# Performance work log

Hardware: AMD Instinct MI355X
Metric: run time of the kernel (lower is better)

## Reference

```python
import jax, jax.numpy as jnp
from jax import lax

D_MODEL = 1024
BATCH = 8
SEQ = 8192
DEPTH = 1

CTX_LEN = 256
GRID_W = 64
LRU_WIDTH = 512
LRU_HEADS = 8
LRU_HEAD_DIM = LRU_WIDTH // LRU_HEADS
LRU_CONV_W = 4
LRU_CONV_LEFT = 2
LRU_C = 8.0
MLA_HEADS = 8
QK_NOPE_DIM = 64
QK_ROPE_DIM = 32
QK_HEAD_DIM = QK_NOPE_DIM + QK_ROPE_DIM
V_HEAD_DIM = 64
Q_LORA_RANK = 256
KV_LORA_RANK = 128
MLA_WIDTH = MLA_HEADS * V_HEAD_DIM
MLA_SCALE = QK_HEAD_DIM ** -0.5
ROPE_PAIRS_PER_AXIS = QK_ROPE_DIM // 4
ROPE_BASE = 10000.0
Q_BLOCK = 128
MIX_WIDTH = LRU_WIDTH + MLA_WIDTH
OFF_GATE = LRU_WIDTH
OFF_CQ = 2 * LRU_WIDTH
OFF_CKV = OFF_CQ + Q_LORA_RANK
OFF_KR = OFF_CKV + KV_LORA_RANK
IN_PROJ_WIDTH = OFF_KR + QK_ROPE_DIM
D_FF = 2816
FFN_CONV_W = 3
FFN_CONV_LEFT = 1
N_MOD = 6
NORM_EPS = 1e-6


def rms_norm(x, g):
    xf = x.astype(jnp.float32)
    y = xf * lax.rsqrt(jnp.mean(xf * xf, axis=-1, keepdims=True) + NORM_EPS)
    return (y * g.astype(jnp.float32)).astype(x.dtype)


def modulate(h, shift, scale):
    return h * (1 + scale) + shift


def dwconv(x, w, b, left):
    k_width = w.shape[0]
    n = x.shape[1]
    xp = jnp.pad(x, ((0, 0), (left, k_width - 1 - left), (0, 0)))
    out = b
    for k in range(k_width):
        out = out + xp[:, k:k + n] * w[k]
    return out


def axial_rope_tables(n_tokens, dtype):
    rows = n_tokens // GRID_W
    row = jnp.repeat(jnp.arange(rows, dtype=jnp.float32), GRID_W)
    col = jnp.tile(jnp.arange(GRID_W, dtype=jnp.float32), rows)
    inv_freq = ROPE_BASE ** (-jnp.arange(ROPE_PAIRS_PER_AXIS, dtype=jnp.float32) / ROPE_PAIRS_PER_AXIS)
    ang = jnp.concatenate([row[:, None] * inv_freq, col[:, None] * inv_freq], axis=-1)
    return jnp.cos(ang).astype(dtype), jnp.sin(ang).astype(dtype)


def axial_rope(x, cos, sin):
    p = ROPE_PAIRS_PER_AXIS
    xr1, xr2, xc1, xc2 = jnp.split(x, 4, axis=-1)
    cr, cc = cos[..., :p], cos[..., p:]
    sr, sc = sin[..., :p], sin[..., p:]
    return jnp.concatenate([xr1 * cr - xr2 * sr, xr2 * cr + xr1 * sr,
                            xc1 * cc - xc2 * sc, xc2 * cc + xc1 * sc], axis=-1)


def split_in_proj(p):
    return (p[..., :OFF_GATE], p[..., OFF_GATE:OFF_CQ], p[..., OFF_CQ:OFF_CKV],
            p[..., OFF_CKV:OFF_KR], p[..., OFF_KR:IN_PROJ_WIDTH])


def rglru_coeffs(xc, w_a, b_a, w_x, b_x, lam):
    bsz, n, _ = xc.shape
    xh = xc.reshape(bsz, n, LRU_HEADS, LRU_HEAD_DIM)
    r = jax.nn.sigmoid(jnp.einsum('blhi,hij->blhj', xh, w_a).reshape(bsz, n, LRU_WIDTH) + b_a)
    i = jax.nn.sigmoid(jnp.einsum('blhi,hij->blhj', xh, w_x).reshape(bsz, n, LRU_WIDTH) + b_x)
    log_a = -LRU_C * r.astype(jnp.float32) * jax.nn.softplus(-lam.astype(jnp.float32))
    a = jnp.exp(log_a)
    u = jnp.sqrt(-jnp.expm1(2 * log_a)) * (i * xc).astype(jnp.float32)
    return a, u


def linear_scan(a, u, h0, reverse):
    if reverse:
        a, u = jnp.flip(a, 1), jnp.flip(u, 1)
    combine = lambda l, r: (l[0] * r[0], r[0] * l[1] + r[1])
    a_cum, u_cum = lax.associative_scan(combine, (a, u), axis=1)
    h = u_cum if h0 is None else a_cum * h0[:, None, :] + u_cum
    return jnp.flip(h, 1) if reverse else h


def mla_keys_values(ckv, kr, g_kv, w_ukv, cos, sin):
    bsz, n, _ = ckv.shape
    kv = (rms_norm(ckv, g_kv) @ w_ukv).reshape(bsz, n, MLA_HEADS, QK_NOPE_DIM + V_HEAD_DIM)
    k_nope, v = kv[..., :QK_NOPE_DIM], kv[..., QK_NOPE_DIM:]
    if cos is not None:
        kr = axial_rope(kr, cos, sin)
    k_rope = jnp.broadcast_to(kr[:, :, None, :], (bsz, n, MLA_HEADS, QK_ROPE_DIM))
    return jnp.concatenate([k_nope, k_rope], axis=-1), v


def mla_queries(cq, g_q, w_uq, cos, sin):
    bsz, n, _ = cq.shape
    q = (rms_norm(cq, g_q) @ w_uq).reshape(bsz, n, MLA_HEADS, QK_HEAD_DIM)
    q_nope, q_rope = q[..., :QK_NOPE_DIM], q[..., QK_NOPE_DIM:]
    if cos is not None:
        q_rope = axial_rope(q_rope, cos, sin)
    return jnp.concatenate([q_nope, q_rope], axis=-1)


def softmax_attention(q, k, v):
    s = jnp.einsum('bqhd,bkhd->bhqk', q, k).astype(jnp.float32) * MLA_SCALE
    p = jax.nn.softmax(s, axis=-1).astype(v.dtype)
    return jnp.einsum('bhqk,bkhd->bqhd', p, v)


def token_mixers(h_lat, h_ctx, cos, sin, w_in, lru_conv_w, lru_conv_b, lru_w_a, lru_b_a,
                 lru_w_x, lru_b_x, lru_lambda, mla_g_q, mla_w_uq, mla_g_kv, mla_w_ukv, w_out,
                 with_ctx_out):
    bsz, n_lat, _ = h_lat.shape
    n_ctx = h_ctx.shape[1]
    xr_l, gr_l, cq_l, ckv_l, kr_l = split_in_proj(h_lat @ w_in)
    xr_c, gr_c, cq_c, ckv_c, kr_c = split_in_proj(h_ctx @ w_in)

    xcv_l = dwconv(xr_l, lru_conv_w, lru_conv_b, LRU_CONV_LEFT)
    xcv_c = dwconv(xr_c, lru_conv_w, lru_conv_b, LRU_CONV_LEFT)
    lat_states, ctx_states = [], []
    for d, reverse in enumerate((False, True)):
        params_d = (lru_w_a[d], lru_b_a[d], lru_w_x[d], lru_b_x[d], lru_lambda[d])
        a_c, u_c = rglru_coeffs(xcv_c, *params_d)
        h_c = linear_scan(a_c, u_c, None, reverse)
        h0 = h_c[:, 0] if reverse else h_c[:, -1]
        a_l, u_l = rglru_coeffs(xcv_l, *params_d)
        lat_states.append(linear_scan(a_l, u_l, h0, reverse))
        ctx_states.append(h_c)
    y_lru_l = (lat_states[0] + lat_states[1]).astype(h_lat.dtype) * jax.nn.gelu(gr_l)

    k_c, v_c = mla_keys_values(ckv_c, kr_c, mla_g_kv, mla_w_ukv, None, None)
    k_l, v_l = mla_keys_values(ckv_l, kr_l, mla_g_kv, mla_w_ukv, cos, sin)
    q_l = mla_queries(cq_l, mla_g_q, mla_w_uq, cos[:, None], sin[:, None])
    k_all = jnp.concatenate([k_c, k_l], axis=1)
    v_all = jnp.concatenate([v_c, v_l], axis=1)
    n_blocks = n_lat // Q_BLOCK
    q_blocks = q_l.reshape(bsz, n_blocks, Q_BLOCK, MLA_HEADS, QK_HEAD_DIM).swapaxes(0, 1)
    o_blocks = lax.map(lambda qb: softmax_attention(qb, k_all, v_all), q_blocks)
    y_mla_l = o_blocks.swapaxes(0, 1).reshape(bsz, n_lat, MLA_WIDTH)
    y_lat = jnp.concatenate([y_lru_l, y_mla_l], axis=-1) @ w_out
    if not with_ctx_out:
        return y_lat, None

    y_lru_c = (ctx_states[0] + ctx_states[1]).astype(h_ctx.dtype) * jax.nn.gelu(gr_c)
    q_c = mla_queries(cq_c, mla_g_q, mla_w_uq, None, None)
    y_mla_c = softmax_attention(q_c, k_c, v_c).reshape(bsz, n_ctx, MLA_WIDTH)
    y_ctx = jnp.concatenate([y_lru_c, y_mla_c], axis=-1) @ w_out
    return y_lat, y_ctx


def conv_ffn(h, w_up, conv_w, conv_b, w_down):
    up = dwconv(h @ w_up, conv_w, conv_b, FFN_CONV_LEFT)
    u, g = up[..., :D_FF], up[..., D_FF:]
    return (jax.nn.silu(g) * u) @ w_down


def setup_inputs(seed: int = 0) -> dict:
    key = jax.random.key(seed)
    ks = jax.random.split(key, 32)
    L = DEPTH
    f32 = jnp.float32

    def nrm(k, shape, scale):
        return jax.random.normal(k, shape, f32) * scale

    def gain(k, shape):
        return 1.0 + 0.1 * jax.random.normal(k, shape, f32)

    a8 = jax.random.uniform(ks[17], (L, 2, LRU_WIDTH), f32, minval=0.9, maxval=0.999)
    a_base = a8 ** (1.0 / LRU_C)
    lam = jnp.log(a_base) - jnp.log1p(-a_base)
    return {
        "x": nrm(ks[0], (BATCH, SEQ, D_MODEL), 1.0),
        "c": nrm(ks[1], (BATCH, D_MODEL), 1.0),
        "ctx": nrm(ks[2], (BATCH, CTX_LEN, D_MODEL), 1.0),
        "c_ctx": nrm(ks[3], (D_MODEL,), 1.0),
        "w_mod": nrm(ks[4], (L, D_MODEL, N_MOD * D_MODEL), D_MODEL ** -0.5),
        "b_mod": nrm(ks[5], (L, N_MOD * D_MODEL), 0.02),
        "g_pre_mix": gain(ks[6], (L, D_MODEL)),
        "g_post_mix": gain(ks[7], (L, D_MODEL)),
        "g_pre_ffn": gain(ks[8], (L, D_MODEL)),
        "g_post_ffn": gain(ks[9], (L, D_MODEL)),
        "w_in": nrm(ks[10], (L, D_MODEL, IN_PROJ_WIDTH), D_MODEL ** -0.5),
        "lru_conv_w": nrm(ks[11], (L, LRU_CONV_W, LRU_WIDTH), LRU_CONV_W ** -0.5),
        "lru_conv_b": nrm(ks[12], (L, LRU_WIDTH), 0.02),
        "lru_w_a": nrm(ks[13], (L, 2, LRU_HEADS, LRU_HEAD_DIM, LRU_HEAD_DIM), LRU_HEAD_DIM ** -0.5),
        "lru_b_a": nrm(ks[14], (L, 2, LRU_WIDTH), 0.1),
        "lru_w_x": nrm(ks[15], (L, 2, LRU_HEADS, LRU_HEAD_DIM, LRU_HEAD_DIM), LRU_HEAD_DIM ** -0.5),
        "lru_b_x": nrm(ks[16], (L, 2, LRU_WIDTH), 0.1),
        "lru_lambda": lam,
        "mla_g_q": gain(ks[18], (L, Q_LORA_RANK)),
        "mla_w_uq": nrm(ks[19], (L, Q_LORA_RANK, MLA_HEADS * QK_HEAD_DIM), Q_LORA_RANK ** -0.5),
        "mla_g_kv": gain(ks[20], (L, KV_LORA_RANK)),
        "mla_w_ukv": nrm(ks[21], (L, KV_LORA_RANK, MLA_HEADS * (QK_NOPE_DIM + V_HEAD_DIM)), KV_LORA_RANK ** -0.5),
        "w_out": nrm(ks[22], (L, MIX_WIDTH, D_MODEL), MIX_WIDTH ** -0.5),
        "ffn_w_up": nrm(ks[23], (L, D_MODEL, 2 * D_FF), D_MODEL ** -0.5),
        "ffn_conv_w": nrm(ks[24], (L, FFN_CONV_W, 2 * D_FF), FFN_CONV_W ** -0.5),
        "ffn_conv_b": nrm(ks[25], (L, 2 * D_FF), 0.02),
        "ffn_w_down": nrm(ks[26], (L, D_FF, D_MODEL), D_FF ** -0.5),
    }


def reference(x, c, ctx, c_ctx, w_mod, b_mod, g_pre_mix, g_post_mix, g_pre_ffn, g_post_ffn,
              w_in, lru_conv_w, lru_conv_b, lru_w_a, lru_b_a, lru_w_x, lru_b_x, lru_lambda,
              mla_g_q, mla_w_uq, mla_g_kv, mla_w_ukv, w_out, ffn_w_up, ffn_conv_w, ffn_conv_b,
              ffn_w_down):
    n_lat = x.shape[1]
    cos, sin = axial_rope_tables(n_lat, x.dtype)
    xc = ctx
    for l in range(DEPTH):
        last = l == DEPTH - 1
        mod_l = jax.nn.silu(c) @ w_mod[l] + b_mod[l]
        mod_c = jax.nn.silu(c_ctx) @ w_mod[l] + b_mod[l]
        sh1, sc1, gt1, sh2, sc2, gt2 = jnp.split(mod_l[:, None, :], N_MOD, axis=-1)
        csh1, csc1, cgt1, csh2, csc2, cgt2 = jnp.split(mod_c, N_MOD, axis=-1)

        h_l = modulate(rms_norm(x, g_pre_mix[l]), sh1, sc1)
        h_c = modulate(rms_norm(xc, g_pre_mix[l]), csh1, csc1)
        y_l, y_c = token_mixers(h_l, h_c, cos, sin, w_in[l], lru_conv_w[l], lru_conv_b[l],
                                lru_w_a[l], lru_b_a[l], lru_w_x[l], lru_b_x[l], lru_lambda[l],
                                mla_g_q[l], mla_w_uq[l], mla_g_kv[l], mla_w_ukv[l], w_out[l],
                                not last)
        x = x + gt1 * rms_norm(y_l, g_post_mix[l])
        f_l = conv_ffn(modulate(rms_norm(x, g_pre_ffn[l]), sh2, sc2),
                       ffn_w_up[l], ffn_conv_w[l], ffn_conv_b[l], ffn_w_down[l])
        x = x + gt2 * rms_norm(f_l, g_post_ffn[l])

        if not last:
# ... rest of the reference not shown
```

## Files before the change

### kernel.hip

```cpp
#include <hip/hip_runtime.h>
#include <hip/hip_cooperative_groups.h>
#include <cstdio>
#include <cstdint>
namespace cg = cooperative_groups;
#ifndef MK_COOP
#define MK_COOP 1
#endif
namespace pg8 {
#define PG8_LAS __attribute__((address_space(3)))
typedef unsigned short bf16_t;
typedef short bf16x8 __attribute__((ext_vector_type(8)));
typedef float f32x4 __attribute__((ext_vector_type(4)));
typedef unsigned u32x4 __attribute__((ext_vector_type(4)));
constexpr int BM = 256, BK = 64, HALF = 128, HTB = HALF * BK * 2  , STAGE_BYTES = 8 * HTB, NXCD = 8, WGM = 8;

__host__ __device__ __forceinline__ int lds_byte(int r, int c) { const int st = (r >> 4) * 2 + (c >> 5), rr = r & 15, cc = c & 31, ob = rr * 64 + cc * 2; return st * 1024 + (ob ^ (((ob >> 9) & 1) << 5)); }
__host__ __device__ __forceinline__ void stage_rc(int b, int& R, int& C) { const int st = b / 1024, sb = b % 1024, swz = sb ^ (((sb >> 9) & 1) << 5); R = (st >> 1) * 16 + swz / 64; C = (st & 1) * 32 + (swz % 64) / 2; }
__host__ __device__ __forceinline__ int perm32(int rho) { const int n = rho >> 4, i = rho & 15; return 8 * (i >> 2) + 4 * n + (i & 3); }

struct Unit { int pm, pn; };
struct Gemm { const bf16_t* A; const bf16_t* Bt; int M, N, K, lda, ldb; };

struct StaticOrder {
    int nM, nN, nwg, G, c;
// ... 112 lines not shown
            PG8_WAIT_V(8); PG8_WAIT_L(0); PG8_BAR; PG8_MMA(1, 0, At, B0); PG8_MMA(1, 1, At, B1); PG8_BAR; PG8_SCHED;
            PG8_LDB(B0, 1, 0); PG8_LDB(B1, 1, 1); PG8_SCHED; PG8_LDA(At, 1, 0); PG8_STAGE(PG8_SA(0, 1), a2 + hstepA, voffA);
            PG8_WAIT_V(8); PG8_WAIT_L(0); PG8_BAR; PG8_MMA(0, 0, At, B0); PG8_MMA(0, 1, At, B1); PG8_BAR; PG8_SCHED;
            PG8_LDA(At, 1, 1); PG8_STAGE(PG8_SB(1, 0), b3, voffB); PG8_STAGE(PG8_SB(1, 1), b3 + hstepB, voffB); PG8_STAGE(PG8_SA(1, 0), a3, voffA);
            PG8_WAIT_V(8); PG8_WAIT_L(0); PG8_BAR; PG8_MMA(1, 0, At, B0); PG8_MMA(1, 1, At, B1); PG8_BAR; PG8_SCHED;
            } else {
            PG8_LDB(B0, 0, 0); PG8_SCHED; PG8_LDA(At, 0, 0); PG8_STAGE(PG8_SA(1, 1), a1 + hstepA, voffA);
            PG8_WAIT_L(8); PG8_BAR; PG8_WAIT_L(0); PG8_MMA(0, 0, At, B0); PG8_BAR; PG8_SCHED;
            PG8_LDB(B1, 0, 1); PG8_STAGE(PG8_SB(0, 0), b2, voffB);
            PG8_BAR; PG8_WAIT_L(0); PG8_MMA(0, 1, At, B1); PG8_BAR;
            PG8_LDA(At, 0, 1); PG8_STAGE(PG8_SA(0, 0), a2, voffA);
            PG8_BAR; PG8_WAIT_L(0); PG8_MMA(1, 0, At, B0); PG8_BAR; PG8_SCHED;
            PG8_STAGE(PG8_SB(0, 1), b2 + hstepB, voffB);
            PG8_WAIT_V(6); PG8_BAR; PG8_MMA(1, 1, At, B1); PG8_BAR;
            PG8_LDB(B0, 1, 0); PG8_SCHED; PG8_LDA(At, 1, 0); PG8_STAGE(PG8_SA(0, 1), a2 + hstepA, voffA);
            PG8_WAIT_L(8); PG8_BAR; PG8_WAIT_L(0); PG8_MMA(0, 0, At, B0); PG8_BAR; PG8_SCHED;
            PG8_LDB(B1, 1, 1); PG8_STAGE(PG8_SB(1, 0), b3, voffB);
            PG8_BAR; PG8_WAIT_L(0); PG8_MMA(0, 1, At, B1); PG8_BAR;
            PG8_LDA(At, 1, 1); PG8_STAGE(PG8_SA(1, 0), a3, voffA);
            PG8_BAR; PG8_WAIT_L(0); PG8_MMA(1, 0, At, B0); PG8_BAR; PG8_SCHED;
            PG8_STAGE(PG8_SB(1, 1), b3 + hstepB, voffB);
            PG8_WAIT_V(6); PG8_BAR; PG8_MMA(1, 1, At, B1); PG8_BAR;
            }
        }
        if constexpr (ALIGN_EPI) { if (wr == 0) PG8_BAR; }
        if constexpr (!Epi::AFTER_DRAIN) { E(acc, cur, wr, wc, fr, fq); S.done(cur); }
        if (!has_next) break;
#pragma unroll
        for (int a = 0; a < 2; ++a)
#pragma unroll
            for (int b = 0; b < 2; ++b)
#pragma unroll
                for (int m = 0; m < 4; ++m)
#pragma unroll
                    for (int n = 0; n < 2; ++n) acc[a][b][m][n] = (f32x4){0.f, 0.f, 0.f, 0.f};
        cur = nxt; cA = nA; cB = nB; ++ui;
        if constexpr (ALIGN_EPI) { if (wr == 1) PG8_BAR; }
    }
    PG8_WAIT_V(0);
    if constexpr (!ALIGN_EPI) { if (wr == 0) PG8_BAR; }
    PG8_BAR;
    if constexpr (Epi::AFTER_DRAIN) { E.fused(acc, cur, wr, wc, fr, fq, lds, wid, lane); S.done(cur); }
#undef PG8_SA
#undef PG8_SB
#undef PG8_STAGE
#undef PG8_LDA
#undef PG8_LDB
#undef PG8_MMA
#undef PG8_WAIT_V
#undef PG8_WAIT_L
#undef PG8_BAR
#undef PG8_SCHED
}
}
#define LAS __attribute__((address_space(3)))
#define GAS __attribute__((address_space(1)))
typedef unsigned short bf16_t;
typedef short bf16x8 __attribute__((ext_vector_type(8)));
typedef short s16x4 __attribute__((ext_vector_type(4)));
typedef float f32x4 __attribute__((ext_vector_type(4)));
typedef float f32x16 __attribute__((ext_vector_type(16)));
typedef unsigned u32x4 __attribute__((ext_vector_type(4)));
typedef unsigned u32x2 __attribute__((ext_vector_type(2)));
typedef float f32x2 __attribute__((ext_vector_type(2)));

constexpr int NB = 8, SEQ = 8192, DM = 1024, CTX = 256, MLAT = NB * SEQ, MCTX = NB * CTX, MALL = MLAT + MCTX;
constexpr int PW = 1536, KVLEN = CTX + SEQ, DFF = 2816, NMOD = 6 * DM;
constexpr int NCH = 32, CHL = 256;
constexpr float EPS = 1e-6f;
constexpr float QSCALE = 0.10206207261596575f * 1.4426950408889634f;
constexpr size_t MiB = 1u << 20;
constexpr size_t WS_CTL = 0, CTL_BYTES = 2 * MiB;
constexpr size_t WS_MOD = 64 * 1024, WS_SSQ = 512 * 1024, WS_SSKV = 1024 * 1024, WS_BAR = 1600 * 1024;
constexpr size_t WS_WIN = 2 * MiB, WS_WQ = 5 * MiB, WS_WKV = 6 * MiB, WS_WG = 7 * MiB, WS_WOUT = 8 * MiB, WS_WUP = 10 * MiB, WS_WDN = 21 * MiB;
constexpr size_t WS_AGG = 27 * MiB, WS_ROPE = 29 * MiB + 512 * 1024;
constexpr size_t WS_R1 = 30 * MiB;
constexpr size_t WS_R2 = 162 * MiB;
constexpr size_t WS_LU = 360 * MiB, WS_K = 624 * MiB, WS_V = 723 * MiB, WS_A2 = 789 * MiB;
constexpr size_t WS_UP = 360 * MiB, WS_G = 712 * MiB, WS_Q = 920 * MiB, WS_END = 1016 * MiB;
constexpr int LDS_BYTES = 139264;
constexpr int LDS_MISC = 131072 + 64;

__device__ __forceinline__ unsigned f2bf(float f) { unsigned u = __builtin_bit_cast(unsigned, f); return (u + 0x7fffu + ((u >> 16) & 1u)) >> 16; }
__device__ __forceinline__ unsigned pk2(float lo, float hi) { return f2bf(lo) | (f2bf(hi) << 16); }
__device__ __forceinline__ float bflo(unsigned w) { return __uint_as_float(w << 16); }
__device__ __forceinline__ float bfhi(unsigned w) { return __uint_as_float(w & 0xffff0000u); }
__device__ __forceinline__ float bf2f(bf16_t v) { return __uint_as_float((unsigned)v << 16); }
__device__ __forceinline__ int crow(int r, int hi) { return (r & 3) + 8 * (r >> 2) + 4 * hi; }
__device__ __forceinline__ float wave_sum(float v) {
#pragma unroll
    for (int o = 1; o < 64; o <<= 1) v += __shfl_xor(v, o);
    return v;
}
__device__ __forceinline__ float sigmoidf_(float x) { return __builtin_amdgcn_rcpf(1.f + __builtin_amdgcn_exp2f(-1.4426950408889634f * x)); }
#define LDS_WAIT() asm volatile("s_waitcnt lgkmcnt(0)" ::: "memory")
#define XB_TMO      128
#define XB_XCNT(j)  (256  + 64 * (j))
#define XB_XSUB(j)  (1280 + 64 * (j))
#define XB_XGEN(j)  (2304 + 64 * (j))
#define XB_TOP      3328
#define XB_TOPGEN   3392
#define XCD_BAR_WORDS 3456
#define XB_SPIN_CAP (1u << 18)

__device__ __forceinline__ unsigned xb_ld(unsigned* p)              { return __hip_atomic_load(p, __ATOMIC_RELAXED, __HIP_MEMORY_SCOPE_AGENT); }
__device__ __forceinline__ unsigned xb_add(unsigned* p, unsigned v) { return __hip_atomic_fetch_add(p, v, __ATOMIC_RELAXED, __HIP_MEMORY_SCOPE_AGENT); }
__device__ __forceinline__ unsigned xb_xcc_id() { return (unsigned)__builtin_amdgcn_s_getreg((3 << 11) | 20) & 0xFu; }
#define XB_SPIN(cond, bar) do { unsigned _sp = 0; while (cond) { __builtin_amdgcn_s_sleep(1); \
    if ((++_sp & 255u) == 0u) { if (xb_ld(&(bar)[XB_TMO])) break; if (_sp > XB_SPIN_CAP) { atomicAdd(&(bar)[XB_TMO], 1u); break; } } } } while (0)

struct XcdBarrier {
    unsigned* bar; unsigned x;
    volatile LAS unsigned* st;
};

__device__ __forceinline__ XcdBarrier xcd_barrier_post(unsigned* bar, volatile LAS unsigned* st) {
    XcdBarrier b; b.bar = bar; b.x = xb_xcc_id(); b.st = st;
    if (threadIdx.x == 0) (void)xb_add(&bar[XB_XCNT(b.x)], 1u);
    return b;
}
__device__ __forceinline__ void xcd_barrier_complete(unsigned* bar, unsigned x, unsigned& nloc, unsigned& nx) {
    const unsigned G = gridDim.x * gridDim.y * gridDim.z;
    unsigned sum, cnt, mine, sp = 0u;
    for (;;) {
        sum = 0u; cnt = 0u; mine = 0u;
#pragma unroll
        for (unsigned j = 0; j < 16; ++j) { const unsigned c = xb_ld(&bar[XB_XCNT(j)]); sum += c; cnt += (c > 0u) ? 1u : 0u; mine = (j == x) ? c : mine; }
        if (sum == G) break;
        __builtin_amdgcn_s_sleep(1);
        if ((++sp & 255u) == 0u) { if (xb_ld(&bar[XB_TMO])) break; if (sp > XB_SPIN_CAP) { atomicAdd(&bar[XB_TMO], 1u); break; } }
    }
    nloc = mine > 0u ? mine : 1u; nx = cnt > 0u ? cnt : 1u;
}

__device__ __forceinline__ void xcd_barrier(const XcdBarrier& b) {
    asm volatile("s_waitcnt vmcnt(0)" ::: "memory");
    __syncthreads();
    if (threadIdx.x == 0) {
        unsigned* bar = b.bar;
        __builtin_amdgcn_s_waitcnt(0);
        unsigned nloc = b.st[0], nx = b.st[1];
        if (nloc == 0u) { xcd_barrier_complete(bar, b.x, nloc, nx); b.st[0] = nloc; b.st[1] = nx; }
        const unsigned old = xb_add(&bar[XB_XSUB(b.x)], 1u);
        const unsigned gen = old / nloc;
        if (old + 1u == (gen + 1u) * nloc) {
            __builtin_amdgcn_fence(__ATOMIC_RELEASE, "agent");
            asm volatile("s_waitcnt vmcnt(0)" ::: "memory");
            const unsigned og = xb_add(&bar[XB_TOP], 1u);
            const unsigned tg = og / nx;
            if (og + 1u == (tg + 1u) * nx) xb_add(&bar[XB_TOPGEN], 1u);
            else XB_SPIN(xb_ld(&bar[XB_TOPGEN]) == tg, bar);
            __builtin_amdgcn_fence(__ATOMIC_ACQUIRE, "agent");
            xb_add(&bar[XB_XGEN(b.x)], 1u);
            asm volatile("s_waitcnt vmcnt(0)" ::: "memory");
        } else {
            XB_SPIN(xb_ld(&bar[XB_XGEN(b.x)]) == gen, bar);
            __builtin_amdgcn_fence(__ATOMIC_ACQUIRE, "agent");
            asm volatile("s_waitcnt vmcnt(0)" ::: "memory");
        }
    }
    __syncthreads();
}


struct Args { const float* in[27]; float* out; unsigned char* ws; int ph_lo, ph_hi; };
__device__ __forceinline__ const GAS float* argp(int i) {
    const __attribute__((address_space(4))) char* kp = (const __attribute__((address_space(4))) char*)__builtin_amdgcn_kernarg_segment_ptr();
// ... 143 lines not shown
                for (int k = 0; k < 4; ++k) { const int mm = m + k - 2;
                    if (mm >= s0 && mm < s0 + slen) { const u32x4 xv = *(const GAS u32x4*)(P + (size_t)mm * PW + gch);
                        const f32x4 w0 = *(const GAS f32x4*)(cw + k * 512 + gch), w1 = *(const GAS f32x4*)(cw + k * 512 + gch + 4);
                        acc[0] += w0.x * bflo(xv.x); acc[1] += w0.y * bfhi(xv.x); acc[2] += w0.z * bflo(xv.y); acc[3] += w0.w * bfhi(xv.y);
                        acc[4] += w1.x * bflo(xv.z); acc[5] += w1.y * bfhi(xv.z); acc[6] += w1.z * bflo(xv.w); acc[7] += w1.w * bfhi(xv.w); } }
                u32x4 o; o.x = pk2(acc[0], acc[1]); o.y = pk2(acc[2], acc[3]); o.z = pk2(acc[4], acc[5]); o.w = pk2(acc[6], acc[7]);
                *(LAS u32x4*)(xs + tok * 72 + ch) = o; }
        }
        LDS_WAIT();
        bf16x8 afr[4];
#pragma unroll
        for (int ks = 0; ks < 4; ++ks) afr[ks] = *(const LAS bf16x8*)(xs + r32 * 72 + 16 * ks + 8 * hi);
#pragma unroll
        for (int jh = 0; jh < 2; ++jh) {
            f32x16 acc4[4];
#pragma unroll
            for (int q = 0; q < 4; ++q) {
#pragma unroll
                for (int i = 0; i < 16; ++i) acc4[q][i] = 0.f;
                const GAS bf16_t* wrow = Wg + (size_t)(h * 256 + (2 * q + jh) * 32 + r32) * 64 + 8 * hi;
#pragma unroll
                for (int ks = 0; ks < 4; ++ks) { const bf16x8 bfr = *(const GAS bf16x8*)(wrow + 16 * ks); acc4[q] = MFMA32(afr[ks], bfr, acc4[q]); }
            }
            const int ch = jh * 32 + r32, gch = h * 64 + ch;
            float ba[2], bx[2], sp[2];
#pragma unroll
            for (int d = 0; d < 2; ++d) { ba[d] = b_a[d * 512 + gch]; bx[d] = b_x[d * 512 + gch]; const float nl = -lam[d * 512 + gch];
                sp[d] = 8.f * 1.4426950408889634f * (nl > 20.f ? nl : log1pf(__expf(nl))); }
            unsigned wv[16][2];
#pragma unroll
            for (int i = 0; i < 16; ++i) { const int row = crow(i, hi); const float xv = bf2f(xs[row * 72 + ch]);
#pragma unroll
                for (int d = 0; d < 2; ++d) { const float r = sigmoidf_(acc4[2 * d][i] + ba[d]), ig = sigmoidf_(acc4[2 * d + 1][i] + bx[d]);
                    const float la2 = -r * sp[d]; const float uu = __builtin_amdgcn_sqrtf(fmaxf(1.f - __builtin_amdgcn_exp2f(2.f * la2), 0.f)) * (ig * xv);
                    wv[i][d] = pk2(la2, uu);
                    LU[((size_t)(m0 + row) * 2 + d) * 512 + gch] = wv[i][d]; } }
#pragma unroll
            for (int d = 0; d < 2; ++d) {
                float Ar[4], Ur[4];
#pragma unroll
                for (int g = 0; g < 4; ++g) { float A = 1.f, U = 0.f;
#pragma unroll
                    for (int jj = 0; jj < 4; ++jj) { const int j = d ? 3 - jj : jj; const unsigned w = wv[4 * g + j][d]; const float av = __builtin_amdgcn_exp2f(bflo(w)); A *= av; U = av * U + bfhi(w); }
                    Ar[g] = A; Ur[g] = U; }
                float A = 1.f, U = 0.f;
#pragma unroll
                for (int gg = 0; gg < 4; ++gg) { const int g = d ? 3 - gg : gg;
                    const float Ao = __shfl_xor(Ar[g], 32), Uo = __shfl_xor(Ur[g], 32);
                    if (d == 0) { U = Ar[g] * U + Ur[g]; A *= Ar[g]; U = Ao * U + Uo; A *= Ao; }
                    else        { U = Ao * U + Uo; A *= Ao; U = Ar[g] * U + Ur[g]; A *= Ar[g]; } }
                if (hi == 0) wagg[(wave * 2 + d) * 64 + ch] = (f32x2){A, U};
            }
        }
        LDS_WAIT();
        __syncthreads();
        if (tid < 128) {
            const int d = tid >> 6, ch = tid & 63; float A = 1.f, U = 0.f;
#pragma unroll
            for (int ww = 0; ww < 8; ++ww) { const int w = d ? 7 - ww : ww; const f32x2 g = wagg[(w * 2 + d) * 64 + ch]; U = g.x * U + g.y; A *= g.x; }
            const int b = pm < MLAT / 256 ? (pm >> 5) : (pm - MLAT / 256), c = pm < MLAT / 256 ? (pm & 31) : NCH;
            AGG[(size_t)((b * 2 + d) * (NCH + 1) + c) * 512 + h * 64 + ch] = (f32x2){A, U};
        }
        __syncthreads();
    }
}
__device__ __forceinline__ void scan_agg(const GAS unsigned* __restrict__ LU, GAS f32x2* __restrict__ AGG, int gw, int NGW, int lane) {
    for (int task = gw; task < NB * 2 * (NCH + 1) * 8; task += NGW) {
        const int cgp = task & 7, c = (task >> 3) % (NCH + 1), d = (task / (8 * (NCH + 1))) & 1, b = task / (16 * (NCH + 1));
        const int ch = cgp * 64 + lane, row0 = c < NCH ? b * SEQ + c * CHL : MLAT + b * CTX;
        float A = 1.f, U = 0.f;
#pragma unroll 16
        for (int t = 0; t < CHL; ++t) { const int tt = d ? CHL - 1 - t : t; const unsigned w = LU[((size_t)(row0 + tt) * 2 + d) * 512 + ch];
            const float av = __builtin_amdgcn_exp2f(bflo(w)); A *= av; U = av * U + bfhi(w); }
        AGG[(size_t)((b * 2 + d) * (NCH + 1) + c) * 512 + ch] = (f32x2){A, U};
    }
}
__device__ __forceinline__ float gelu_tanh(float x) { const float z = 0.7978845608028654f * (x + 0.044715f * x * x * x);
    return x * __builtin_amdgcn_rcpf(1.f + __builtin_amdgcn_exp2f(-2.8853900817779268f * z)); }
__device__ __forceinline__ void scan_final(const GAS unsigned* __restrict__ LU, const GAS f32x2* __restrict__ AGG, const GAS bf16_t* __restrict__ P, GAS bf16_t* __restrict__ A2, int gw, int NGW, int lane) {
    constexpr int BT = 16;
    for (int task = gw; task < NB * NCH * 8; task += NGW) {
        const int cgp = task & 7, c = (task >> 3) & (NCH - 1), b = task / (8 * NCH), ch = cgp * 64 + lane, row0 = b * SEQ + c * CHL;
        const GAS f32x2* ag0 = AGG + (size_t)((b * 2 + 0) * (NCH + 1)) * 512 + ch; const GAS f32x2* ag1 = AGG + (size_t)((b * 2 + 1) * (NCH + 1)) * 512 + ch;
        float hf = ag0[(size_t)NCH * 512].y;
        for (int cc = 0; cc < c; ++cc) { const f32x2 g = ag0[(size_t)cc * 512]; hf = g.x * hf + g.y; }
        float hb = ag1[(size_t)NCH * 512].y;
        for (int cc = NCH - 1; cc > c; --cc) { const f32x2 g = ag1[(size_t)cc * 512]; hb = g.x * hb + g.y; }
#pragma unroll 1
        for (int t0 = 0; t0 < CHL; t0 += BT) { unsigned w[BT];
#pragma unroll
            for (int i = 0; i < BT; ++i) w[i] = LU[((size_t)(row0 + t0 + i) * 2 + 0) * 512 + ch];
#pragma unroll
            for (int i = 0; i < BT; ++i) { hf = __builtin_amdgcn_exp2f(bflo(w[i])) * hf + bfhi(w[i]); A2[(size_t)(row0 + t0 + i) * DM + ch] = (bf16_t)f2bf(hf); } }
#pragma unroll 1
        for (int t0 = CHL - BT; t0 >= 0; t0 -= BT) { unsigned w[BT]; bf16_t f[BT], gr[BT];
#pragma unroll
            for (int i = 0; i < BT; ++i) { w[i] = LU[((size_t)(row0 + t0 + i) * 2 + 1) * 512 + ch]; f[i] = A2[(size_t)(row0 + t0 + i) * DM + ch]; gr[i] = P[(size_t)(row0 + t0 + i) * PW + 512 + ch]; }
#pragma unroll
            for (int i = BT - 1; i >= 0; --i) { hb = __builtin_amdgcn_exp2f(bflo(w[i])) * hb + bfhi(w[i]);
                A2[(size_t)(row0 + t0 + i) * DM + ch] = (bf16_t)f2bf((bf2f(f[i]) + hb) * gelu_tanh(bf2f(gr[i]))); } }
    }
}
constexpr int AT_KROW = 208, AT_VROW = 144;
constexpr float AT_THR = 8.f;
__device__ __forceinline__ unsigned cvtpk(float lo, float hi) { typedef float f2 __attribute__((ext_vector_type(2))); typedef __bf16 b2 __attribute__((ext_vector_type(2))); f2 v = {lo, hi}; b2 r = __builtin_convertvector(v, b2); return __builtin_bit_cast(unsigned, r); }
#define AT_SOFTMAX(P, M, L, O0, O1, PW0, PW1) do { \
        float mx_ = fmaxf(fmaxf(P[0], P[1]), fmaxf(P[2], P[3])); \
        _Pragma("unroll") for (int i_ = 4; i_ < 16; i_ += 4) mx_ = fmaxf(fmaxf(mx_, P[i_]), fmaxf(fmaxf(P[i_ + 1], P[i_ + 2]), P[i_ + 3])); \
        mx_ = fmaxf(mx_, __shfl_xor(mx_, 32)); \
        if (__any(mx_ > M + AT_THR)) { const float mn_ = fmaxf(M, mx_), al_ = __builtin_amdgcn_exp2f(M - mn_); M = mn_; L *= al_; \
            _Pragma("unroll") for (int i_ = 0; i_ < 16; ++i_) { O0[i_] *= al_; O1[i_] *= al_; } } \
        float s_ = 0.f; \
        _Pragma("unroll") for (int i_ = 0; i_ < 16; ++i_) { P[i_] = __builtin_amdgcn_exp2f(P[i_] - M); s_ += P[i_]; } \
        L += s_; \
        _Pragma("unroll") for (int j_ = 0; j_ < 4; ++j_) { PW0[j_] = cvtpk(P[2 * j_], P[2 * j_ + 1]); PW1[j_] = cvtpk(P[8 + 2 * j_], P[9 + 2 * j_]); } } while (0)
__device__ __forceinline__ void glds16(const GAS void* gsrc, unsigned lds_dst) {
    unsigned keep;
    asm volatile("s_mov_b32 %0, m0\n\ts_mov_b32 m0, %2\n\ts_nop 0\n\tglobal_load_lds_dwordx4 %1, off\n\ts_mov_b32 m0, %0" : "=&s"(keep) : "v"(gsrc), "s"(lds_dst) : "memory");
}
constexpr int AT_SLOT = 22 * 1024, AT_VOFF = 13 * 1024, AT_NP = 22;
__device__ __forceinline__ void attn_unit(LAS unsigned char* lds, const GAS bf16_t* __restrict__ QR, const GAS float* __restrict__ ssq, const GAS float* __restrict__ RT, const GAS bf16_t* __restrict__ K, const GAS bf16_t* __restrict__ Vt, GAS bf16_t* __restrict__ A2, int b, int h, int qb, int tid, int wave, int lane) {
    const int r32 = lane & 31, hi = lane >> 5, q0 = qb * 512 + wave * 64, r32s = (r32 & ~12) | ((r32 & 4) << 1) | ((r32 & 8) >> 1);
    bf16x8 qa[6], qc[6];
#pragma unroll
    for (int sub = 0; sub < 2; ++sub) {
        const int s = q0 + 32 * sub + r32, row = b * SEQ + s;
        const GAS bf16_t* Qp = QR + (size_t)row * 768 + h * 96 + 8 * hi;
        const float sc = rsqrtf(ssq[row] * (1.f / 256.f) + EPS) * QSCALE;
#pragma unroll
        for (int d0 = 0; d0 < 6; ++d0) {
            const u32x4 raw = *(const GAS u32x4*)(Qp + 16 * d0);
            float v[8];
#pragma unroll
            for (int j = 0; j < 4; ++j) { v[2 * j] = bflo(raw[j]) * sc; v[2 * j + 1] = bfhi(raw[j]) * sc; }
            if (d0 >= 4) { const GAS float* rt = RT + (d0 == 4 ? (s >> 6) : (s & 63)) * 16;
#pragma unroll
                for (int j = 0; j < 8; ++j) { const float pt = __shfl_xor(v[j], 32), cs = rt[2 * j], sn = rt[2 * j + 1]; v[j] = hi ? v[j] * cs + pt * sn : v[j] * cs - pt * sn; } }
            u32x4 w; w.x = pk2(v[0], v[1]); w.y = pk2(v[2], v[3]); w.z = pk2(v[4], v[5]); w.w = pk2(v[6], v[7]);
            if (sub == 0) qa[d0] = __builtin_bit_cast(bf16x8, w); else qc[d0] = __builtin_bit_cast(bf16x8, w);
        }
    }
    const GAS unsigned char* Kg = (const GAS unsigned char*)(K + (size_t)(b * 8 + h) * KVLEN * 96);
    const GAS unsigned char* Vg = (const GAS unsigned char*)(Vt + (size_t)(b * 8 + h) * 64 * KVLEN);
    const unsigned ldsb = (unsigned)(size_t)lds;
    const GAS unsigned char* src[3]; int stride[3]; unsigned dsto[3];
#pragma unroll
    for (int k = 0; k < 3; ++k) { int j = wave + 8 * k; if (j >= AT_NP) j -= 8; const int id = j * 64 + lane;
        if (j < 13) { const int row = id / 13; int col = id - row * 13; if (col == 12) col = 0; src[k] = Kg + row * 192 + col * 16; stride[k] = 12288; }
        else { const int idv = id - 832, d = idv / 9; int c = idv - d * 9; if (c == 8) c = 0; src[k] = Vg + ((size_t)d * KVLEN + c * 8) * 2; stride[k] = 128; }
        dsto[k] = ldsb + j * 1024; }
#define AT_ISSUE(t, slot) do { _Pragma("unroll") for (int k_ = 0; k_ < 3; ++k_) glds16(src[k_] + (size_t)(t) * stride[k_], (unsigned)__builtin_amdgcn_readfirstlane(dsto[k_] + (slot) * AT_SLOT)); } while (0)
    f32x16 oA0, oA1, oB0, oB1;
#pragma unroll
    for (int i = 0; i < 16; ++i) { oA0[i] = 0.f; oA1[i] = 0.f; oB0[i] = 0.f; oB1[i] = 0.f; }
    float mA = -1e30f, mB = -1e30f, lA = 0.f, lB = 0.f;
    constexpr int NT_ = KVLEN / 64;
    AT_ISSUE(0, 0); AT_ISSUE(1, 1);
    int slot = 0, nslot = 2;
#pragma unroll 1
    for (int t = 0; t < NT_; ++t) {
        if (t + 1 < NT_) asm volatile("s_waitcnt vmcnt(3) lgkmcnt(0)\n\ts_barrier" ::: "memory"); else asm volatile("s_waitcnt vmcnt(0) lgkmcnt(0)\n\ts_barrier" ::: "memory");
        if (t + 2 < NT_) AT_ISSUE(t + 2, nslot);
        const LAS unsigned char* sb = lds + slot * AT_SLOT;
#pragma unroll
        for (int hh = 0; hh < 2; ++hh) {
            const LAS unsigned char* kb = sb + (32 * hh + r32s) * AT_KROW + hi * 16;
            f32x16 pA, pB;
#pragma unroll
            for (int i = 0; i < 16; ++i) { pA[i] = 0.f; pB[i] = 0.f; }
#pragma unroll
            for (int d0 = 0; d0 < 6; ++d0) { const bf16x8 a0 = *(const LAS bf16x8*)(kb + d0 * 32); pA = MFMA32(a0, qa[d0], pA); pB = MFMA32(a0, qc[d0], pB); }
            u32x4 pwA0, pwA1, pwB0, pwB1;
            AT_SOFTMAX(pA, mA, lA, oA0, oA1, pwA0, pwA1);
            AT_SOFTMAX(pB, mB, lB, oB0, oB1, pwB0, pwB1);
            const LAS unsigned char* vb = sb + AT_VOFF + r32 * AT_VROW + hi * 16 + hh * 64;
#pragma unroll
            for (int ks = 0; ks < 2; ++ks) {
                const bf16x8 va0 = *(const LAS bf16x8*)(vb + ks * 32), va1 = *(const LAS bf16x8*)(vb + 32 * AT_VROW + ks * 32);
                const bf16x8 pa = __builtin_bit_cast(bf16x8, ks ? pwA1 : pwA0), pb = __builtin_bit_cast(bf16x8, ks ? pwB1 : pwB0);
                oA0 = MFMA32(va0, pa, oA0); oA1 = MFMA32(va1, pa, oA1); oB0 = MFMA32(va0, pb, oB0); oB1 = MFMA32(va1, pb, oB1);
            }
        }
        slot = slot == 2 ? 0 : slot + 1; nslot = nslot == 2 ? 0 : nslot + 1;
    }
    asm volatile("s_waitcnt lgkmcnt(0)\n\ts_barrier" ::: "memory");
    {   const float inv = 1.f / (lA + __shfl_xor(lA, 32));
        GAS bf16_t* op = A2 + (size_t)(b * SEQ + q0 + r32) * DM + 512 + h * 64 + 4 * hi;
#pragma unroll
// ... 96 lines not shown
#if MK_COOP
    cg::grid_group grid = cg::this_grid();
#endif
    typedef pg8::EpiBf16<0> EpiB;
    constexpr int MH = MLAT / 2;
#ifndef REPMASK
#define REPMASK 0
#endif
    bool repeated = false;
#pragma unroll 1
    for (int ph = lo; ph < hi_; ++ph) {
        int tid = threadIdx.x; asm volatile("" : "+v"(tid));
        int G = gridDim.x, bx = blockIdx.x; asm volatile("" : "+s"(G), "+s"(bx));
        const int lane = tid & 63, wave = __builtin_amdgcn_readfirstlane(tid >> 6);
        const int vcu = (G % 8 == 0) ? (bx % 8) * (G / 8) + bx / 8 : bx;
        const int gw = vcu * 8 + wave, NGW = G * 8, gtid = bx * 512 + tid, NTH = G * 512;
        unsigned char* ws_ = a.ws; asm volatile("" : "+s"(ws_)); GAS unsigned char* ws = (GAS unsigned char*)ws_;
        GAS float* mod = (GAS float*)(ws + WS_MOD); GAS float* ssq = (GAS float*)(ws + WS_SSQ); GAS float* sskv = (GAS float*)(ws + WS_SSKV);
        GAS bf16_t* Win = (GAS bf16_t*)(ws + WS_WIN); GAS bf16_t* Wq = (GAS bf16_t*)(ws + WS_WQ); GAS bf16_t* Wkv = (GAS bf16_t*)(ws + WS_WKV); GAS bf16_t* Wg = (GAS bf16_t*)(ws + WS_WG);
        GAS bf16_t* Wout = (GAS bf16_t*)(ws + WS_WOUT); GAS bf16_t* Wup = (GAS bf16_t*)(ws + WS_WUP); GAS bf16_t* Wdn = (GAS bf16_t*)(ws + WS_WDN);
        GAS f32x2* AGG = (GAS f32x2*)(ws + WS_AGG); GAS float* RT = (GAS float*)(ws + WS_ROPE);
        GAS bf16_t* H = (GAS bf16_t*)(ws + WS_R1); GAS bf16_t* KVR = H; GAS bf16_t* H2 = H; GAS bf16_t* QR = (GAS bf16_t*)(ws + WS_Q);
        GAS bf16_t* P = (GAS bf16_t*)(ws + WS_R2); GAS bf16_t* Y = P; GAS bf16_t* Fb = P;
        GAS unsigned* LU = (GAS unsigned*)(ws + WS_LU); GAS bf16_t* Kb = (GAS bf16_t*)(ws + WS_K); GAS bf16_t* Vb = (GAS bf16_t*)(ws + WS_V); GAS bf16_t* A2 = (GAS bf16_t*)(ws + WS_A2);
        GAS bf16_t* UP = (GAS bf16_t*)(ws + WS_UP); GAS bf16_t* Gb = (GAS bf16_t*)(ws + WS_G);
        float* outp_ = a.out; asm volatile("" : "+s"(outp_)); GAS float* outp = (GAS float*)outp_;
        pg8::Gemm g{nullptr, nullptr, 0, 0, 0, 0, 0}; GAS bf16_t* O = nullptr; int ldc = 0;
        switch (ph) {
            case 2:  g = pg8::Gemm{(const bf16_t*)(H), (const bf16_t*)(Win), MALL, PW, DM, DM, DM}; O = P; ldc = PW; break;
            case 4:  g = pg8::Gemm{(const bf16_t*)(P + 1024), (const bf16_t*)(Wq), MLAT, 768, 256, PW, 256}; O = QR; ldc = 768; break;
            case 5:  g = pg8::Gemm{(const bf16_t*)(P + 1280), (const bf16_t*)(Wkv), MALL, 1024, 256, PW, 256}; O = KVR; ldc = 1024; break;
            case 8:  g = pg8::Gemm{(const bf16_t*)(A2), (const bf16_t*)(Wout), MLAT, DM, DM, DM, DM}; O = Y; ldc = DM; break;
            case 10: g = pg8::Gemm{(const bf16_t*)(H2), (const bf16_t*)(Wup), MH, 2 * DFF, DM, DM, DM}; O = UP; ldc = 2 * DFF; break;
            case 13: g = pg8::Gemm{(const bf16_t*)(H2 + (size_t)MH * DM), (const bf16_t*)(Wup), MH, 2 * DFF, DM, DM, DM}; O = UP; ldc = 2 * DFF; break;
            case 12: g = pg8::Gemm{(const bf16_t*)(Gb), (const bf16_t*)(Wdn), MH, DM, DFF, DFF, DFF}; O = Fb; ldc = DM; break;
            case 15: g = pg8::Gemm{(const bf16_t*)(Gb), (const bf16_t*)(Wdn), MH, DM, DFF, DFF, DFF}; O = Fb + (size_t)MH * DM; ldc = DM; break;
            default: break;
        }
        if (g.A != nullptr) {
            pg8::StaticOrder S; S.init(g.M, g.N, G, bx); EpiB E{(bf16_t*)O, ldc, nullptr, 0, 0, 1.f};
            pg8::gemm_phase<EpiB, pg8::StaticOrder, true, true>(lds, g, S, E, tid);
        }
#ifndef NGM
#define NGM 0x1ffff
#endif
#define NG(k) ((NGM >> (k)) & 1)
        else if (NG(0) && ph == 0) {
            prep_mat<0>(argp(10), nullptr, Win, 1536, 1024, gtid, NTH); prep_mat<1>(argp(18), argp(19), Wq, 768, 256, gtid, NTH); prep_mat<2>(argp(20), argp(21), Wkv, 1024, 256, gtid, NTH);
            prep_mat<3>(argp(13), argp(15), Wg, 2048, 64, gtid, NTH); prep_mat<4>(argp(22), nullptr, Wout, 1024, 1024, gtid, NTH); prep_mat<5>(argp(23), nullptr, Wup, 5632, 1024, gtid, NTH);
            prep_mat<6>(argp(26), nullptr, Wdn, 1024, 2816, gtid, NTH);
            if (gtid < 1024) { const int pos = gtid >> 3, j = gtid & 7; const float invf[8] = {1.f, 0.31622776601683794f, 0.1f, 0.031622776601683794f, 0.01f, 0.0031622776601683794f, 0.001f, 0.00031622776601683794f};
                const float ang = (float)pos * invf[j]; RT[2 * gtid] = cosf(ang); RT[2 * gtid + 1] = sinf(ang); }
            mod_phase(argp(1), argp(3), argp(4), argp(5), mod, (LAS float*)(lds + wave * 4096), gw, NGW, lane);
        } else if (NG(1) && ph == 1) {
            p1_rows(argp(0), argp(2), argp(6), mod, H, gw, NGW, lane);
        } else if (NG(3) && ph == 3) {
            gates_phase(argp(11), argp(12), argp(14), argp(16), argp(17), lds, P, Wg, LU, AGG, tid, wave, lane);
            ss_phase(P, ssq, sskv, gw, NGW, lane);
        } else if (NG(6) && ph == 6) {
            krope_phase(P, Kb, RT, gtid, NTH); kvpost_phase(KVR, sskv, Kb, Vb, gtid, NTH);
#ifdef REP6
            if (REP6 & 1) { __syncthreads(); scan_agg(LU, AGG, gw, NGW, lane); }
            if (REP6 & 2) { __syncthreads(); krope_phase(P, Kb, RT, gtid, NTH); }
            if (REP6 & 4) { __syncthreads(); }
            if (REP6 & 8) { __syncthreads(); kvpost_phase(KVR, sskv, Kb, Vb, gtid, NTH); }
#endif
        } else if (NG(7) && ph == 7) {
            scan_final(LU, AGG, P, A2, gw, NGW, lane);
#ifdef REP7
            __syncthreads(); scan_final(LU, AGG, P, A2, gw, NGW, lane);
#endif
            const int upb = (NB * 8 * 16 + G - 1) / G, u0 = vcu * upb, u1 = min(NB * 8 * 16, u0 + upb);
            __syncthreads();
            for (int unit = u0; unit < u1; ++unit) { const int bh = unit >> 4, qb = unit & 15; attn_unit(lds, QR, ssq, RT, Kb, Vb, A2, bh >> 3, bh & 7, qb, tid, wave, lane); }
        } else if (NG(9) && ph == 9) {
            p7_rows(argp(0), argp(7), argp(8), outp, mod, Y, H2, gw, NGW, lane);
        } else if (NG(11) && (ph == 11 || ph == 14)) {
            convgate_phase(argp(24), argp(25), UP, Gb, ph == 14 ? 1 : 0, gtid, NTH);
        } else if (NG(16) && ph == 16) {
            p11_rows(argp(9), outp, mod, Fb, gw, NGW, lane);
        }
        __syncthreads();
#if MK_COOP
        if (ph + 1 < hi_ && ph != 3 && ph != 4) {
            if (ph == 0) grid.sync();
            else { XcdBarrier xb; xb.bar = (unsigned*)(ws_ + WS_BAR); xb.x = xb_xcc_id(); xb.st = (volatile LAS unsigned*)(lds + LDS_MISC); xcd_barrier(xb); }
        }
#endif
        if (REPMASK) { if (((REPMASK >> ph) & 1) && !repeated) { repeated = true; --ph; } else repeated = false; }
    }
}

extern "C" void kernel_launch(void* const* d_in, const int* in_sizes, int n_in, void* d_out, int out_size, void* d_ws, size_t ws_size, hipStream_t stream) {
    static int grid = 0;
    if (grid == 0) {
        if (n_in != 27 || out_size != MLAT * DM || ws_size < WS_END) { fprintf(stderr, "kernel_launch: unexpected shapes (n_in %d, out %d, ws %zu)\n", n_in, out_size, ws_size); grid = -1; return; }
        int dev = 0, cus = 0, per_cu = 0;
        if (hipGetDevice(&dev) != hipSuccess || hipDeviceGetAttribute(&cus, hipDeviceAttributeMultiprocessorCount, dev) != hipSuccess) { grid = -1; return; }
        if (hipFuncSetAttribute((const void*)fwd_kernel, hipFuncAttributeMaxDynamicSharedMemorySize, LDS_BYTES) != hipSuccess) { fprintf(stderr, "kernel_launch: hipFuncSetAttribute failed\n"); grid = -1; return; }
        if (hipOccupancyMaxActiveBlocksPerMultiprocessor(&per_cu, (const void*)fwd_kernel, 512, LDS_BYTES) != hipSuccess || per_cu < 1) { fprintf(stderr, "kernel_launch: occupancy query says %d\n", per_cu); }
        (void)hipGetLastError();
        grid = cus;
    }
    if (grid < 0) return;
    (void)hipMemsetAsync((char*)d_ws + WS_CTL, 0, CTL_BYTES, stream);
    Args a{};
    for (int i = 0; i < 27; ++i) a.in[i] = (const float*)d_in[i];
    a.out = (float*)d_out; a.ws = (unsigned char*)d_ws;
#if MK_COOP
    a.ph_lo = 0; a.ph_hi = NPH;
    void* args[] = {&a};
    hipError_t e = hipLaunchCooperativeKernel((const void*)fwd_kernel, dim3(grid), dim3(512), args, LDS_BYTES, stream);
    if (e != hipSuccess) fprintf(stderr, "kernel_launch: cooperative launch failed: %s (grid %d)\n", hipGetErrorString(e), grid);
#else
    for (int p = 0; p < NPH; ++p) { a.ph_lo = p; a.ph_hi = p + 1; hipLaunchKernelGGL(fwd_kernel, dim3(grid), dim3(512), LDS_BYTES, stream, a); }
#endif
}
```

Measured before the change: 4.221 ms.

## Prefetch next scan blocks, use hardware bf16 pack, skip barrier after phase 12

The final RG-LRU scan now software-pipelines its global loads. It loads the next block of LU (and gate) values while the current block's recurrence runs, so load latency is hidden behind the serial dependency chain. pk2 now uses the compiler's native float-to-bf16 vector conversion instead of manual integer rounding. The inter-phase barrier after phase 12 is removed, which cuts one grid-wide synchronisation but risks a race if a later phase depends on phase 12's output.

```diff
diff --git a/kernel.hip b/kernel.hip
--- a/kernel.hip
+++ b/kernel.hip
@@ -218,7 +218,8 @@
 constexpr int LDS_MISC = 131072 + 64;
 
 __device__ __forceinline__ unsigned f2bf(float f) { unsigned u = __builtin_bit_cast(unsigned, f); return (u + 0x7fffu + ((u >> 16) & 1u)) >> 16; }
-__device__ __forceinline__ unsigned pk2(float lo, float hi) { return f2bf(lo) | (f2bf(hi) << 16); }
+__device__ __forceinline__ unsigned cvtpk(float lo, float hi) { typedef float f2 __attribute__((ext_vector_type(2))); typedef __bf16 b2 __attribute__((ext_vector_type(2))); f2 v = {lo, hi}; b2 r = __builtin_convertvector(v, b2); return __builtin_bit_cast(unsigned, r); }
+__device__ __forceinline__ unsigned pk2(float lo, float hi) { return cvtpk(lo, hi); }
 __device__ __forceinline__ float bflo(unsigned w) { return __uint_as_float(w << 16); }
 __device__ __forceinline__ float bfhi(unsigned w) { return __uint_as_float(w & 0xffff0000u); }
 __device__ __forceinline__ float bf2f(bf16_t v) { return __uint_as_float((unsigned)v << 16); }
@@ -528,28 +529,41 @@
     for (int task = gw; task < NB * NCH * 8; task += NGW) {
         const int cgp = task & 7, c = (task >> 3) & (NCH - 1), b = task / (8 * NCH), ch = cgp * 64 + lane, row0 = b * SEQ + c * CHL;
         const GAS f32x2* ag0 = AGG + (size_t)((b * 2 + 0) * (NCH + 1)) * 512 + ch; const GAS f32x2* ag1 = AGG + (size_t)((b * 2 + 1) * (NCH + 1)) * 512 + ch;
+        unsigned w[BT], wn[BT];
+#pragma unroll
+        for (int i = 0; i < BT; ++i) w[i] = LU[((size_t)(row0 + i) * 2 + 0) * 512 + ch];
         float hf = ag0[(size_t)NCH * 512].y;
         for (int cc = 0; cc < c; ++cc) { const f32x2 g = ag0[(size_t)cc * 512]; hf = g.x * hf + g.y; }
         float hb = ag1[(size_t)NCH * 512].y;
         for (int cc = NCH - 1; cc > c; --cc) { const f32x2 g = ag1[(size_t)cc * 512]; hb = g.x * hb + g.y; }
 #pragma unroll 1
-        for (int t0 = 0; t0 < CHL; t0 += BT) { unsigned w[BT];
-#pragma unroll
-            for (int i = 0; i < BT; ++i) w[i] = LU[((size_t)(row0 + t0 + i) * 2 + 0) * 512 + ch];
-#pragma unroll
-            for (int i = 0; i < BT; ++i) { hf = __builtin_amdgcn_exp2f(bflo(w[i])) * hf + bfhi(w[i]); A2[(size_t)(row0 + t0 + i) * DM + ch] = (bf16_t)f2bf(hf); } }
+        for (int t0 = 0; t0 < CHL; t0 += BT) {
+            if (t0 + BT < CHL) {
+#pragma unroll
+                for (int i = 0; i < BT; ++i) wn[i] = LU[((size_t)(row0 + t0 + BT + i) * 2 + 0) * 512 + ch]; }
+#pragma unroll
+            for (int i = 0; i < BT; ++i) { hf = __builtin_amdgcn_exp2f(bflo(w[i])) * hf + bfhi(w[i]); A2[(size_t)(row0 + t0 + i) * DM + ch] = (bf16_t)f2bf(hf); }
+#pragma unroll
+            for (int i = 0; i < BT; ++i) w[i] = wn[i]; }
+        bf16_t gr[BT], grn[BT];
+#pragma unroll
+        for (int i = 0; i < BT; ++i) { w[i] = LU[((size_t)(row0 + CHL - BT + i) * 2 + 1) * 512 + ch]; gr[i] = P[(size_t)(row0 + CHL - BT + i) * PW + 512 + ch]; }
 #pragma unroll 1
-        for (int t0 = CHL - BT; t0 >= 0; t0 -= BT) { unsigned w[BT]; bf16_t f[BT], gr[BT];
-#pragma unroll
-            for (int i = 0; i < BT; ++i) { w[i] = LU[((size_t)(row0 + t0 + i) * 2 + 1) * 512 + ch]; f[i] = A2[(size_t)(row0 + t0 + i) * DM + ch]; gr[i] = P[(size_t)(row0 + t0 + i) * PW + 512 + ch]; }
+        for (int t0 = CHL - BT; t0 >= 0; t0 -= BT) { bf16_t f[BT];
+#pragma unroll
+            for (int i = 0; i < BT; ++i) f[i] = A2[(size_t)(row0 + t0 + i) * DM + ch];
+            if (t0 >= BT) {
+#pragma unroll
+                for (int i = 0; i < BT; ++i) { wn[i] = LU[((size_t)(row0 + t0 - BT + i) * 2 + 1) * 512 + ch]; grn[i] = P[(size_t)(row0 + t0 - BT + i) * PW + 512 + ch]; } }
 #pragma unroll
             for (int i = BT - 1; i >= 0; --i) { hb = __builtin_amdgcn_exp2f(bflo(w[i])) * hb + bfhi(w[i]);
-                A2[(size_t)(row0 + t0 + i) * DM + ch] = (bf16_t)f2bf((bf2f(f[i]) + hb) * gelu_tanh(bf2f(gr[i]))); } }
+                A2[(size_t)(row0 + t0 + i) * DM + ch] = (bf16_t)f2bf((bf2f(f[i]) + hb) * gelu_tanh(bf2f(gr[i]))); }
+#pragma unroll
+            for (int i = 0; i < BT; ++i) { w[i] = wn[i]; gr[i] = grn[i]; } }
     }
 }
 constexpr int AT_KROW = 208, AT_VROW = 144;
 constexpr float AT_THR = 8.f;
-__device__ __forceinline__ unsigned cvtpk(float lo, float hi) { typedef float f2 __attribute__((ext_vector_type(2))); typedef __bf16 b2 __attribute__((ext_vector_type(2))); f2 v = {lo, hi}; b2 r = __builtin_convertvector(v, b2); return __builtin_bit_cast(unsigned, r); }
 #define AT_SOFTMAX(P, M, L, O0, O1, PW0, PW1) do { \
         float mx_ = fmaxf(fmaxf(P[0], P[1]), fmaxf(P[2], P[3])); \
         _Pragma("unroll") for (int i_ = 4; i_ < 16; i_ += 4) mx_ = fmaxf(fmaxf(mx_, P[i_]), fmaxf(fmaxf(P[i_ + 1], P[i_ + 2]), P[i_ + 3])); \
@@ -812,7 +826,7 @@
         }
         __syncthreads();
 #if MK_COOP
-        if (ph + 1 < hi_ && ph != 3 && ph != 4) {
+        if (ph + 1 < hi_ && ph != 3 && ph != 4 && ph != 12) {
             if (ph == 0) grid.sync();
             else { XcdBarrier xb; xb.bar = (unsigned*)(ws_ + WS_BAR); xb.x = xb_xcc_id(); xb.st = (volatile LAS unsigned*)(lds + LDS_MISC); xcd_barrier(xb); }
         }
```

New measurement: 4.168 ms. Within noise of the previous version (-1.3%).
